# Optimization experiments

Measured on AMD Instinct MI355X. Metric: run time of the kernel, lower is better.

Reference implementation:

```python
import math
import jax, jax.numpy as jnp
from jax import lax

D_MODEL = 1024
BATCH = 8
SEQ = 2048
DEPTH = 4

CHUNK = 64
Q_BLOCK = 128
N_MEM = 256
EPS = 1e-6
F32 = jnp.float32

GLA_HEADS = 4
GLA_DK = 32
GLA_DV = 64
GLA_GATE_RANK = 16
GLA_GATE_TAU = 16.0
GLA_QK = GLA_HEADS * GLA_DK
GLA_V = GLA_HEADS * GLA_DV
S5_GROUPS = 16
S5_GROUP_CH = 16
S5_STATE = 64
S5_WIDTH = S5_GROUPS * S5_GROUP_CH
S5_DT_MIN = 1e-3
S5_DT_MAX = 1e-1
FOX_HEADS = 8
FOX_DH = 64
FOX_W = FOX_HEADS * FOX_DH
XA_HEADS = 4
XA_DH = D_MODEL // XA_HEADS
D_FF = 2816
N_BRANCH = 3
IN_SIZES = (GLA_QK, GLA_QK, GLA_V, GLA_V, GLA_GATE_RANK, S5_WIDTH, FOX_W, FOX_W, FOX_W, FOX_HEADS, N_BRANCH * D_MODEL)
D_IN = GLA_QK + GLA_QK + GLA_V + GLA_V + GLA_GATE_RANK + S5_WIDTH + 3 * FOX_W + FOX_HEADS + N_BRANCH * D_MODEL


def rms_norm(x, g):
    xf = x.astype(F32)
    y = xf * lax.rsqrt(jnp.mean(xf * xf, axis=-1, keepdims=True) + EPS)
    return (y * g.astype(F32)).astype(x.dtype)


def swiglu(h, w_gu, w_down):
    gate, up = jnp.split(h @ w_gu, 2, axis=-1)
    return (jax.nn.silu(gate) * up) @ w_down


def split_cols(p, sizes):
    outs, off = [], 0
    for s in sizes:
        outs.append(p[..., off:off + s])
        off += s
    return outs


def gla_chunked(q, k, v, log_a):
    b, l, h, dk = q.shape
    dv = v.shape[-1]
    n = l // CHUNK

    def to_chunks(t):
        return t.astype(F32).reshape(b, n, CHUNK, h, t.shape[-1]).transpose(0, 3, 1, 2, 4)

    qc = to_chunks(q) * (dk ** -0.5)
    kc = to_chunks(k)
    vc = to_chunks(v)
    g = jnp.cumsum(to_chunks(log_a), axis=3)
    g_last = g[:, :, :, -1:, :]
    eg, ieg = jnp.exp(g), jnp.exp(-g)
    q_fwd = qc * eg
    a_fwd = jnp.einsum('bhnid,bhnjd->bhnij', q_fwd, kc * ieg)
    a_bwd = jnp.einsum('bhnid,bhnjd->bhnij', qc * ieg, kc * eg)
    lower = jnp.tril(jnp.ones((CHUNK, CHUNK), dtype=bool))
    attn = jnp.where(lower, a_fwd, a_bwd)
    o_intra = jnp.einsum('bhnij,bhnje->bhnie', attn, vc)
    ds = jnp.einsum('bhncd,bhnce->nbhde', kc * jnp.exp(g_last - g), vc)
    decay = jnp.exp(g_last[:, :, :, 0, :]).transpose(2, 0, 1, 3)

    def step(s, inp):
        d, dsn = inp
        return d[..., None] * s + dsn, s

    _, s_prev = lax.scan(step, jnp.zeros((b, h, dk, dv), F32), (decay, ds))
    o_inter = jnp.einsum('bhncd,nbhde->bhnce', q_fwd, s_prev)
    o = (o_intra + o_inter).transpose(0, 2, 3, 1, 4).reshape(b, l, h, dv)
    return o.astype(v.dtype)


def s5_ssm(u, a_re, a_im, log_dt, b_re, b_im, c_re, c_im, d_skip):
    bsz, l, _ = u.shape
    uf = u.astype(F32).reshape(bsz, l, S5_GROUPS, S5_GROUP_CH)
    lam_re = jnp.minimum(a_re.astype(F32), -1e-4)
    lam_im = a_im.astype(F32)
    dt = jnp.exp(log_dt.astype(F32))[:, None]
    mag = jnp.exp(lam_re * dt)
    ab_re = mag * jnp.cos(lam_im * dt)
    ab_im = mag * jnp.sin(lam_im * dt)
    den = lam_re * lam_re + lam_im * lam_im
    z_re = ((ab_re - 1.0) * lam_re + ab_im * lam_im) / den
    z_im = (ab_im * lam_re - (ab_re - 1.0) * lam_im) / den
    br, bi = b_re.astype(F32), b_im.astype(F32)
    bb_re = z_re[..., None] * br - z_im[..., None] * bi
    bb_im = z_re[..., None] * bi + z_im[..., None] * br
    bu_re = jnp.einsum('gph,blgh->blgp', bb_re, uf)
    bu_im = jnp.einsum('gph,blgh->blgp', bb_im, uf)

    def combine(e1, e2):
        a1r, a1i, b1r, b1i = e1
        a2r, a2i, b2r, b2i = e2
        return (a2r * a1r - a2i * a1i, a2r * a1i + a2i * a1r,
                a2r * b1r - a2i * b1i + b2r, a2r * b1i + a2i * b1r + b2i)

    shp = bu_re.shape
    _, _, x_re, x_im = lax.associative_scan(
        combine, (jnp.broadcast_to(ab_re, shp), jnp.broadcast_to(ab_im, shp), bu_re, bu_im), axis=1)
    y = (jnp.einsum('ghp,blgp->blgh', c_re.astype(F32), x_re)
         - jnp.einsum('ghp,blgp->blgh', c_im.astype(F32), x_im))
    y = y + d_skip.astype(F32).reshape(S5_GROUPS, S5_GROUP_CH) * uf
    return y.reshape(bsz, l, S5_WIDTH).astype(u.dtype)


def forgetting_attention(q, k, v, log_f):
    b, l, h, dh = q.shape
    fcum = jnp.cumsum(log_f, axis=1).transpose(0, 2, 1)
    qh, kh, vh = (t.transpose(0, 2, 1, 3) for t in (q, k, v))
    scale = dh ** -0.5
    neg = jnp.finfo(F32).min
    outs = []
    for i in range(l // Q_BLOCK):
        s0, s1 = i * Q_BLOCK, (i + 1) * Q_BLOCK
        logits = (jnp.einsum('bhqd,bhkd->bhqk', qh[:, :, s0:s1], kh[:, :, :s1]).astype(F32) * scale
                  + fcum[:, :, s0:s1, None] - fcum[:, :, None, :s1])
        mask = (s0 + jnp.arange(Q_BLOCK))[:, None] >= jnp.arange(s1)[None, :]
        p = jax.nn.softmax(jnp.where(mask, logits, neg), axis=-1)
        outs.append(jnp.einsum('bhqk,bhkd->bhqd', p.astype(vh.dtype), vh[:, :, :s1]))
    o = jnp.concatenate(outs, axis=2)
    return o.transpose(0, 2, 1, 3).reshape(b, l, h * dh)


def hybrid_mixer(h, w_in, gla_gate_w, gla_gate_b, gla_norm_g, w_gla_up,
                 s5_a_re, s5_a_im, s5_log_dt, s5_b_re, s5_b_im, s5_c_re, s5_c_im, s5_d,
                 s5_glu_w, s5_glu_b, w_s5_up, fox_f_b, w_fox_up, w_mix_out):
    b, l, _ = h.shape
    (gq, gk, gv, gr, gdown, su, fq, fk, fv, ff, gates) = split_cols(h @ w_in, IN_SIZES)
    log_a = jax.nn.log_sigmoid((gdown @ gla_gate_w + gla_gate_b).astype(F32)) / GLA_GATE_TAU
    o = gla_chunked(gq.reshape(b, l, GLA_HEADS, GLA_DK), gk.reshape(b, l, GLA_HEADS, GLA_DK),
                    gv.reshape(b, l, GLA_HEADS, GLA_DV), log_a.reshape(b, l, GLA_HEADS, GLA_DK))
    o = rms_norm(o, gla_norm_g.reshape(GLA_HEADS, GLA_DV)).reshape(b, l, GLA_V)
    gla_out = (o * jax.nn.silu(gr)) @ w_gla_up
    y = jax.nn.gelu(s5_ssm(su, s5_a_re, s5_a_im, s5_log_dt, s5_b_re, s5_b_im, s5_c_re, s5_c_im, s5_d))
    s5_out = (y * jax.nn.sigmoid(y @ s5_glu_w + s5_glu_b)) @ w_s5_up
    log_f = jax.nn.log_sigmoid(ff.astype(F32) + fox_f_b.astype(F32))
    fo = forgetting_attention(fq.reshape(b, l, FOX_HEADS, FOX_DH), fk.reshape(b, l, FOX_HEADS, FOX_DH),
                              fv.reshape(b, l, FOX_HEADS, FOX_DH), log_f)
    fox_out = fo @ w_fox_up
    g = jax.nn.sigmoid(gates.reshape(b, l, N_BRANCH, D_MODEL))
    mix = g[:, :, 0] * gla_out + g[:, :, 1] * s5_out + g[:, :, 2] * fox_out
    return mix @ w_mix_out


def memory_cross_attention(h, mem_n, w_q, w_kv, w_o):
    b, l, _ = h.shape
    m = mem_n.shape[1]
    q = (h @ w_q).reshape(b, l, XA_HEADS, XA_DH)
    k, v = jnp.split(mem_n @ w_kv, 2, axis=-1)
    k = k.reshape(b, m, XA_HEADS, XA_DH)
    v = v.reshape(b, m, XA_HEADS, XA_DH)
    logits = jnp.einsum('blhd,bmhd->bhlm', q, k).astype(F32) * (XA_DH ** -0.5)
    p = jax.nn.softmax(logits, axis=-1)
    o = jnp.einsum('bhlm,bmhd->blhd', p.astype(v.dtype), v).reshape(b, l, D_MODEL)
    return o @ w_o


def _normal(key, shape, scale):
    return jax.random.normal(key, shape, F32) * scale


def _gain(key, shape):
    return 1.0 + 0.02 * jax.random.normal(key, shape, F32)


def setup_inputs(seed: int = 0) -> dict:
    key = jax.random.key(seed)
    ks = list(jax.random.split(key, 48))
    L, D, P, G, HC = DEPTH, D_MODEL, S5_STATE, S5_GROUPS, S5_GROUP_CH
    inp = {}
    inp['x'] = _normal(ks[0], (BATCH, SEQ, D), 1.0)
    inp['mem'] = _normal(ks[1], (BATCH, N_MEM, D), 1.0)
    inp['ffn1_pre_g'] = _gain(ks[2], (L, D))
    inp['ffn1_w_gu'] = _normal(ks[3], (L, D, 2 * D_FF), D ** -0.5)
    inp['ffn1_w_down'] = _normal(ks[4], (L, D_FF, D), D_FF ** -0.5)
    inp['ffn1_post_g'] = _gain(ks[5], (L, D))
    inp['mix_pre_g'] = _gain(ks[6], (L, D))
    inp['w_in'] = _normal(ks[7], (L, D, D_IN), D ** -0.5)
    inp['gla_gate_w'] = _normal(ks[8], (L, GLA_GATE_RANK, GLA_QK), GLA_GATE_RANK ** -0.5)
    inp['gla_gate_b'] = _normal(ks[9], (L, GLA_QK), 0.1)
    inp['gla_norm_g'] = _gain(ks[10], (L, GLA_V))
    inp['w_gla_up'] = _normal(ks[11], (L, GLA_V, D), GLA_V ** -0.5)
    inp['s5_a_re'] = -0.5 + _normal(ks[12], (L, G, P), 0.01)
    inp['s5_a_im'] = jnp.pi * jnp.arange(P, dtype=F32) + _normal(ks[13], (L, G, P), 0.01)
    inp['s5_log_dt'] = jax.random.uniform(ks[14], (L, G), F32, math.log(S5_DT_MIN), math.log(S5_DT_MAX))
    inp['s5_b_re'] = _normal(ks[15], (L, G, P, HC), (HC ** -0.5) * math.sqrt(0.5))
    inp['s5_b_im'] = _normal(ks[16], (L, G, P, HC), (HC ** -0.5) * math.sqrt(0.5))
    inp['s5_c_re'] = _normal(ks[17], (L, G, HC, P), (P ** -0.5) * math.sqrt(0.5))
    inp['s5_c_im'] = _normal(ks[18], (L, G, HC, P), (P ** -0.5) * math.sqrt(0.5))
    inp['s5_d'] = _normal(ks[19], (L, S5_WIDTH), 1.0)
    inp['s5_glu_w'] = _normal(ks[20], (L, S5_WIDTH, S5_WIDTH), S5_WIDTH ** -0.5)
    inp['s5_glu_b'] = _normal(ks[21], (L, S5_WIDTH), 0.01)
    inp['w_s5_up'] = _normal(ks[22], (L, S5_WIDTH, D), S5_WIDTH ** -0.5)
    inp['fox_f_b'] = 2.0 + _normal(ks[23], (L, FOX_HEADS), 0.1)
    inp['w_fox_up'] = _normal(ks[24], (L, FOX_W, D), FOX_W ** -0.5)
    inp['w_mix_out'] = _normal(ks[25], (L, D, D), D ** -0.5)
    inp['mix_post_g'] = _gain(ks[26], (L, D))
    inp['xa_pre_g'] = _gain(ks[27], (L, D))
    inp['xa_mem_g'] = _gain(ks[28], (L, D))
    inp['xa_w_q'] = _normal(ks[29], (L, D, D), D ** -0.5)
    inp['xa_w_kv'] = _normal(ks[30], (L, D, 2 * D), D ** -0.5)
    inp['xa_w_o'] = _normal(ks[31], (L, D, D), D ** -0.5)
    inp['xa_post_g'] = _gain(ks[32], (L, D))
    inp['ffn2_pre_g'] = _gain(ks[33], (L, D))
    inp['ffn2_w_gu'] = _normal(ks[34], (L, D, 2 * D_FF), D ** -0.5)
    inp['ffn2_w_down'] = _normal(ks[35], (L, D_FF, D), D_FF ** -0.5)
    inp['ffn2_post_g'] = _gain(ks[36], (L, D))
    return inp


def reference(x, mem, ffn1_pre_g, ffn1_w_gu, ffn1_w_down, ffn1_post_g,
              mix_pre_g, w_in, gla_gate_w, gla_gate_b, gla_norm_g, w_gla_up,
              s5_a_re, s5_a_im, s5_log_dt, s5_b_re, s5_b_im, s5_c_re, s5_c_im, s5_d,
              s5_glu_w, s5_glu_b, w_s5_up, fox_f_b, w_fox_up, w_mix_out, mix_post_g,
              xa_pre_g, xa_mem_g, xa_w_q, xa_w_kv, xa_w_o, xa_post_g,
              ffn2_pre_g, ffn2_w_gu, ffn2_w_down, ffn2_post_g):
    for l in range(DEPTH):
        h = rms_norm(x, ffn1_pre_g[l])
        x = x + 0.5 * rms_norm(swiglu(h, ffn1_w_gu[l], ffn1_w_down[l]), ffn1_post_g[l])
        h = rms_norm(x, mix_pre_g[l])
# ... rest of the reference not shown
```

## Files before the change

kernel.hip:

```cpp
#include <hip/hip_runtime.h>
#include <hip/hip_cooperative_groups.h>
#include <cstdio>
#include <cstdint>
namespace cg = cooperative_groups;
namespace pg8 {
#define PG8_LAS __attribute__((address_space(3)))
typedef unsigned short bf16_t;
typedef short bf16x8 __attribute__((ext_vector_type(8)));
typedef float f32x4 __attribute__((ext_vector_type(4)));
typedef unsigned u32x4 __attribute__((ext_vector_type(4)));
constexpr int BM = 256, BK = 64, HALF = 128, HTB = HALF * BK * 2  , STAGE_BYTES = 8 * HTB, NXCD = 8, WGM = 8;

__host__ __device__ __forceinline__ int lds_byte(int r, int c) { const int st = (r >> 4) * 2 + (c >> 5), rr = r & 15, cc = c & 31, ob = rr * 64 + cc * 2; return st * 1024 + (ob ^ (((ob >> 9) & 1) << 5)); }
__host__ __device__ __forceinline__ void stage_rc(int b, int& R, int& C) { const int st = b / 1024, sb = b % 1024, swz = sb ^ (((sb >> 9) & 1) << 5); R = (st >> 1) * 16 + swz / 64; C = (st & 1) * 32 + (swz % 64) / 2; }
__host__ __device__ __forceinline__ int perm32(int rho) { const int n = rho >> 4, i = rho & 15; return 8 * (i >> 2) + 4 * n + (i & 3); }

struct Unit { int pm, pn; };
struct Gemm { const bf16_t* A; const bf16_t* Bt; int M, N, K; };

struct StaticOrder {
    int nM, nN, nwg, G, c;
    __host__ __device__ void init(int M, int N, int G_, int c_) { nM = M / BM; nN = N / BM; nwg = nM * nN; G = G_; c = c_; }
    __host__ __device__ bool next(int i, Unit& u) const {
        const long L = (long)i * G + c; if (L >= nwg) return false;
        int wgid = (int)L; { const int q = nwg / NXCD, r = nwg % NXCD, xcd = wgid % NXCD, off = wgid / NXCD; wgid = (xcd < r ? xcd * (q + 1) : r * (q + 1) + (xcd - r) * q) + off; }
        const int nig = WGM * nN, gid = wgid / nig, fm = gid * WGM, gsz = (nM - fm) < WGM ? (nM - fm) : WGM;
        u.pm = fm + ((wgid % nig) % gsz); u.pn = (wgid % nig) / gsz; return true;
    }
    __device__ __forceinline__ void a_ready(const Unit&) const {}
    __device__ __forceinline__ void done(const Unit&) const {}
};

__device__ __forceinline__ unsigned cvt_pk_bf16(float lo, float hi) { unsigned r; asm volatile("v_cvt_pk_bf16_f32 %0, %1, %2" : "=v"(r) : "v"(lo), "v"(hi)); return r; }
typedef float f32x2 __attribute__((ext_vector_type(2)));
typedef unsigned u32x2 __attribute__((ext_vector_type(2)));
__device__ __forceinline__ float fast_sigmoid(float x) { return __builtin_amdgcn_rcpf(1.0f + __expf(-x)); }
__device__ __forceinline__ float bf_lo(unsigned w) { return __uint_as_float(w << 16); }
__device__ __forceinline__ float bf_hi(unsigned w) { return __uint_as_float(w & 0xffff0000u); }
struct EpiBf16 {
    static constexpr bool PERM = true, AFTER_DRAIN = false;
    bf16_t* O; int ldc;
    __device__ __forceinline__ void operator()(const f32x4 (&acc)[2][2][4][2], const Unit& u, int wr, int wc, int fr, int fq) const {
        const int row0 = u.pm * BM + wr * 64 + fr; const int col0 = u.pn * BM + wc * 32 + 8 * fq;
#pragma unroll
        for (int ai = 0; ai < 2; ++ai)
#pragma unroll
            for (int m = 0; m < 4; ++m) { bf16_t* rowp = O + (size_t)(row0 + ai * HALF + m * 16) * ldc + col0;
#pragma unroll
                for (int bj = 0; bj < 2; ++bj) { const f32x4 v0 = acc[ai][bj][m][0], v1 = acc[ai][bj][m][1];
                    u32x4 w; w.x = cvt_pk_bf16(v0[0], v0[1]); w.y = cvt_pk_bf16(v0[2], v0[3]); w.z = cvt_pk_bf16(v1[0], v1[1]); w.w = cvt_pk_bf16(v1[2], v1[3]);
                    *(u32x4*)(rowp + bj * HALF) = w; } }
    }
};
struct EpiSwiGLU {
    static constexpr bool PERM = true, AFTER_DRAIN = false;
    bf16_t* O; int ldc;
    __device__ __forceinline__ void operator()(const f32x4 (&acc)[2][2][4][2], const Unit& u, int wr, int wc, int fr, int fq) const {
        const int row0 = u.pm * BM + wr * 64 + fr; const int col0 = u.pn * HALF + wc * 32 + 8 * fq;
#pragma unroll
        for (int ai = 0; ai < 2; ++ai)
#pragma unroll
            for (int m = 0; m < 4; ++m) { bf16_t* rowp = O + (size_t)(row0 + ai * HALF + m * 16) * ldc + col0;
                float r[8];
#pragma unroll
                for (int n = 0; n < 2; ++n)
#pragma unroll
                    for (int j = 0; j < 4; ++j) { const float g = acc[ai][0][m][n][j], up = acc[ai][1][m][n][j]; r[n * 4 + j] = g * fast_sigmoid(g) * up; }
                u32x4 w; w.x = cvt_pk_bf16(r[0], r[1]); w.y = cvt_pk_bf16(r[2], r[3]); w.z = cvt_pk_bf16(r[4], r[5]); w.w = cvt_pk_bf16(r[6], r[7]);
                *(u32x4*)rowp = w; }
    }
};
struct EpiF32 {
    static constexpr bool PERM = false, AFTER_DRAIN = false;
    float* O; int ldc;
    __device__ __forceinline__ void operator()(const f32x4 (&acc)[2][2][4][2], const Unit& u, int wr, int wc, int fr, int fq) const {
        const int row0 = u.pm * BM + wr * 64 + fr; const int col0 = u.pn * BM + wc * 32 + 4 * fq;
#pragma unroll
        for (int ai = 0; ai < 2; ++ai)
#pragma unroll
            for (int m = 0; m < 4; ++m) { float* rowp = O + (size_t)(row0 + ai * HALF + m * 16) * ldc + col0;
#pragma unroll
                for (int bj = 0; bj < 2; ++bj)
#pragma unroll
                    for (int n = 0; n < 2; ++n) *(f32x4*)(rowp + bj * HALF + n * 16) = acc[ai][bj][m][n]; }
    }
};
template <int MODE> struct EpiMerge {
    static constexpr bool PERM = false, AFTER_DRAIN = false;
    float* F; bf16_t* B; const bf16_t* G; int ldg;
    __device__ __forceinline__ void operator()(const f32x4 (&acc)[2][2][4][2], const Unit& u, int wr, int wc, int fr, int fq) const {
        const int row0 = u.pm * BM + wr * 64 + fr; const int col0 = u.pn * BM + wc * 32 + 4 * fq;
#pragma unroll
        for (int ai = 0; ai < 2; ++ai)
#pragma unroll
            for (int m = 0; m < 4; ++m) { const size_t row = (size_t)(row0 + ai * HALF + m * 16);
#pragma unroll
                for (int bj = 0; bj < 2; ++bj)
#pragma unroll
                    for (int n = 0; n < 2; ++n) { const int c = col0 + bj * HALF + n * 16;
                        const u32x2 gw = *(const u32x2*)(G + row * ldg + c);
                        f32x4 s; s[0] = fast_sigmoid(bf_lo(gw.x)); s[1] = fast_sigmoid(bf_hi(gw.x)); s[2] = fast_sigmoid(bf_lo(gw.y)); s[3] = fast_sigmoid(bf_hi(gw.y));
                        f32x4 v = s * acc[ai][bj][m][n];
                        float* fp = F + row * 1024 + c;
                        if (MODE >= 1) v += *(const f32x4*)fp;
                        if (MODE <= 1) *(f32x4*)fp = v;
                        else { u32x2 w; w.x = cvt_pk_bf16(v[0], v[1]); w.y = cvt_pk_bf16(v[2], v[3]); *(u32x2*)(B + row * 1024 + c) = w; } } }
    }
};

template <int MODE> struct EpiBf16VT {
    static constexpr bool PERM = true, AFTER_DRAIN = false;
    bf16_t* O; int ldc; bf16_t* VT;
    __device__ __forceinline__ void operator()(const f32x4 (&acc)[2][2][4][2], const Unit& u, int wr, int wc, int fr, int fq) const {
        const int row0 = u.pm * BM + wr * 64 + fr; const int col0 = u.pn * BM + wc * 32 + 8 * fq;
        const bool tr = MODE == 0 ? (u.pn == 8 || u.pn == 9) : (u.pn >= 4);
        if (!tr) {
#pragma unroll
            for (int ai = 0; ai < 2; ++ai)
#pragma unroll
                for (int m = 0; m < 4; ++m) { bf16_t* rowp = O + (size_t)(row0 + ai * HALF + m * 16) * ldc + col0;
#pragma unroll
                    for (int bj = 0; bj < 2; ++bj) { const f32x4 v0 = acc[ai][bj][m][0], v1 = acc[ai][bj][m][1];
                        u32x4 w; w.x = cvt_pk_bf16(v0[0], v0[1]); w.y = cvt_pk_bf16(v0[2], v0[3]); w.z = cvt_pk_bf16(v1[0], v1[1]); w.w = cvt_pk_bf16(v1[2], v1[3]);
                        *(u32x4*)(rowp + bj * HALF) = w; } }
        } else {
            bf16_t* vp; int sbj, sn, sj;
            if (MODE == 0) { vp = VT + ((size_t)((((u.pm * BM) >> 11) * 8 + (u.pn - 8) * 4 + (wc >> 1)) * 64 + (wc & 1) * 32 + 8 * fq)) * 2048 + ((u.pm * BM) & 2047) + wr * 64 + fr; sbj = 2 * 64 * 2048; sn = 4 * 2048; sj = 2048; }
            else           { vp = VT + ((size_t)((u.pm * 4 + (u.pn - 4)) * 256 + wc * 32 + 8 * fq)) * 256 + wr * 64 + fr; sbj = 128 * 256; sn = 4 * 256; sj = 256; }
#pragma unroll
            for (int ai = 0; ai < 2; ++ai)
#pragma unroll
                for (int m = 0; m < 4; ++m)
#pragma unroll
                    for (int bj = 0; bj < 2; ++bj)
#pragma unroll
                        for (int n = 0; n < 2; ++n) { bf16_t* q = vp + bj * sbj + n * sn + ai * HALF + m * 16;
                            const unsigned w0 = cvt_pk_bf16(acc[ai][bj][m][n][0], acc[ai][bj][m][n][1]), w1 = cvt_pk_bf16(acc[ai][bj][m][n][2], acc[ai][bj][m][n][3]);
                            q[0] = (bf16_t)(w0 & 0xffffu); q[sj] = (bf16_t)(w0 >> 16); q[2 * sj] = (bf16_t)(w1 & 0xffffu); q[3 * sj] = (bf16_t)(w1 >> 16); }
        }
    }
};
template <class Epi, class Sched, bool ALIGN_EPI = false, bool SP2 = false>
__device__ __forceinline__ void gemm_phase(PG8_LAS unsigned char* lds, const Gemm g, const Sched& S, const Epi& E, const int tid) {
    const int wid = __builtin_amdgcn_readfirstlane(tid >> 6), lane = tid & 63, wr = wid >> 2, wc = wid & 3, fr = lane & 15, fq = lane >> 4;
    const int K = g.K, nt = K / BK;
    unsigned voffA[2], voffB[2];
#pragma unroll
    for (int i = 0; i < 2; ++i) { int R, C; stage_rc(tid * 16 + i * 8192, R, C); const int Rb = Epi::PERM ? ((R & ~31) + perm32(R & 31)) : R;
        voffA[i] = (unsigned)(R * K + C) * 2u; voffB[i] = (unsigned)(Rb * K + C) * 2u; }
    const size_t kstep = (size_t)(BK * 2);
    const size_t hstep = (size_t)HALF * K * 2;
    const size_t tstep = 2 * hstep;
    const unsigned ldsw = (unsigned)wid * 1024u;
    const int aoff = lds_byte(wr * 64 + fr, fq * 8), boff = lds_byte(wc * 32 + fr, fq * 8);
#define PG8_SA(b, h) (((b) * 2 + (h)) * HTB)
#define PG8_SB(b, h) ((4 + (b) * 2 + (h)) * HTB)
#define PG8_STAGE(bufoff, gbase, voff) do { _Pragma("unroll") for (int _i = 0; _i < 2; ++_i) \
        __builtin_amdgcn_global_load_lds((const unsigned*)((const char*)(gbase) + (voff)[_i]), (PG8_LAS unsigned*)(lds + (bufoff) + ldsw + _i * 8192), 16, 0, 0); } while (0)
#define PG8_LDA(dst, b, h) do { _Pragma("unroll") for (int m = 0; m < 4; ++m) _Pragma("unroll") for (int k = 0; k < 2; ++k) dst[m][k] = *(const PG8_LAS bf16x8*)(lds + PG8_SA(b, h) + aoff + m * 2048 + k * 1024); } while (0)
#define PG8_LDB(dst, b, h) do { _Pragma("unroll") for (int n = 0; n < 2; ++n) _Pragma("unroll") for (int k = 0; k < 2; ++k) dst[n][k] = *(const PG8_LAS bf16x8*)(lds + PG8_SB(b, h) + boff + n * 2048 + k * 1024); } while (0)
#define PG8_MMA(ai, bj, At, Bt) do { __builtin_amdgcn_s_setprio(1); _Pragma("unroll") for (int m = 0; m < 4; ++m) _Pragma("unroll") for (int n = 0; n < 2; ++n) _Pragma("unroll") for (int k = 0; k < 2; ++k) \
        acc[ai][bj][m][n] = __builtin_amdgcn_mfma_f32_16x16x32_bf16(Bt[n][k], At[m][k], acc[ai][bj][m][n], 0, 0, 0); __builtin_amdgcn_s_setprio(0); } while (0)
#define PG8_WAIT_V(n) asm volatile("s_waitcnt vmcnt(" #n ")" ::: "memory")
#define PG8_WAIT_L(n) asm volatile("s_waitcnt lgkmcnt(" #n ")" ::: "memory")
#define PG8_BAR __builtin_amdgcn_s_barrier()
#define PG8_SCHED __builtin_amdgcn_sched_barrier(0)
    Unit cur, nxt; int ui = 0;
    if (!S.next(0, cur)) return;
    f32x4 acc[2][2][4][2];
#pragma unroll
    for (int a = 0; a < 2; ++a)
#pragma unroll
        for (int b = 0; b < 2; ++b)
#pragma unroll
            for (int m = 0; m < 4; ++m)
#pragma unroll
                for (int n = 0; n < 2; ++n) acc[a][b][m][n] = (f32x4){0.f, 0.f, 0.f, 0.f};
    bf16x8 At[4][2], B0[2][2], B1[2][2];
    const char* cA = (const char*)g.A + (size_t)cur.pm * tstep; const char* cB = (const char*)g.Bt + (size_t)cur.pn * tstep;
    S.a_ready(cur);
    if constexpr (SP2) {
        PG8_STAGE(PG8_SB(0, 0), cB, voffB); PG8_STAGE(PG8_SB(0, 1), cB + hstep, voffB); PG8_STAGE(PG8_SA(0, 0), cA, voffA); PG8_STAGE(PG8_SA(0, 1), cA + hstep, voffA);
        if (wr == 1) PG8_BAR;
        PG8_WAIT_V(2); PG8_BAR;
        PG8_STAGE(PG8_SB(1, 0), cB + kstep, voffB); PG8_STAGE(PG8_SA(1, 0), cA + kstep, voffA); PG8_STAGE(PG8_SB(1, 1), cB + hstep + kstep, voffB);
        PG8_WAIT_V(6); PG8_BAR;
    } else {
        PG8_STAGE(PG8_SB(0, 0), cB, voffB); PG8_STAGE(PG8_SA(0, 0), cA, voffA); PG8_STAGE(PG8_SB(0, 1), cB + hstep, voffB); PG8_STAGE(PG8_SA(0, 1), cA + hstep, voffA);
        if (wr == 1) PG8_BAR;
// ... 636 lines not shown
    char* sb = lds + slot * 52480;
    bf16* QFb = (bf16*)sb; bf16* QIb = QFb + 2560; bf16* KIb = QIb + 2560; bf16* KEb = KIb + 2560;
    bf16* Vt = (bf16*)(sb + 20480); bf16* ATb = (bf16*)(sb + 29696); bf16* SPt = (bf16*)(sb + 38912); float* Gs = (float*)(sb + 44032);
    float* GD = (float*)(lds + 104960);
    __syncthreads();
    if (tid < 128) { const int tt = tid >> 1, hf = tid & 1; const v4u w = *(const v4u*)(P + (size_t)(row0 + tt) * LDP + PC_GD + 8 * hf); float* d = GD + tt * 16 + 8 * hf;
        d[0] = bflo(w.x); d[1] = bfhi(w.x); d[2] = bflo(w.y); d[3] = bfhi(w.y); d[4] = bflo(w.z); d[5] = bfhi(w.z); d[6] = bflo(w.w); d[7] = bfhi(w.w); }
    for (int hp = 0; hp < 2; ++hp) {
        const int h = 2 * hp + slot;
        const bf16* prow = P + (size_t)(row0 + t) * LDP;
        const v4u qw = *(const v4u*)(prow + PC_GQ + h * 32 + 8 * c4);
        const v4u kw = *(const v4u*)(prow + PC_GK + h * 32 + 8 * c4);
        { const v4u v0 = *(const v4u*)(prow + PC_GV + h * 64 + 16 * c4), v1 = *(const v4u*)(prow + PC_GV + h * 64 + 16 * c4 + 8);
          bf16* vt = Vt + (16 * c4) * 72 + t;
          vt[0 * 72] = (bf16)(v0.x & 0xffffu); vt[1 * 72] = (bf16)(v0.x >> 16); vt[2 * 72] = (bf16)(v0.y & 0xffffu); vt[3 * 72] = (bf16)(v0.y >> 16);
          vt[4 * 72] = (bf16)(v0.z & 0xffffu); vt[5 * 72] = (bf16)(v0.z >> 16); vt[6 * 72] = (bf16)(v0.w & 0xffffu); vt[7 * 72] = (bf16)(v0.w >> 16);
          vt[8 * 72] = (bf16)(v1.x & 0xffffu); vt[9 * 72] = (bf16)(v1.x >> 16); vt[10 * 72] = (bf16)(v1.y & 0xffffu); vt[11 * 72] = (bf16)(v1.y >> 16);
          vt[12 * 72] = (bf16)(v1.z & 0xffffu); vt[13 * 72] = (bf16)(v1.z >> 16); vt[14 * 72] = (bf16)(v1.w & 0xffffu); vt[15 * 72] = (bf16)(v1.w >> 16); }
        __syncthreads();
#pragma unroll
        for (int i = 0; i < 8; ++i) { const int d = 8 * c4 + i; float z = gbias[h * 32 + d];
#pragma unroll
            for (int r = 0; r < 16; ++r) z += GD[t * 16 + r] * gw[r * 128 + h * 32 + d];
            Gs[t * 33 + d] = logsig(z) * (1.0f / 16.0f); }
        __syncthreads();
        if (st < 32) { float v[64];
#pragma unroll
            for (int tt = 0; tt < 64; ++tt) v[tt] = Gs[tt * 33 + st];
#pragma unroll
            for (int tt = 1; tt < 64; ++tt) v[tt] += v[tt - 1];
#pragma unroll
            for (int tt = 0; tt < 64; ++tt) Gs[tt * 33 + st] = v[tt]; }
        __syncthreads();
        { const float qv[8] = {bflo(qw.x), bfhi(qw.x), bflo(qw.y), bfhi(qw.y), bflo(qw.z), bfhi(qw.z), bflo(qw.w), bfhi(qw.w)};
          const float kv[8] = {bflo(kw.x), bfhi(kw.x), bflo(kw.y), bfhi(kw.y), bflo(kw.z), bfhi(kw.z), bflo(kw.w), bfhi(kw.w)};
          float qf[8], qi[8], ki[8], ke[8];
#pragma unroll
          for (int i = 0; i < 8; ++i) { const float g = Gs[t * 33 + 8 * c4 + i]; const float eg = expf(g), ieg = expf(-g); const float q = qv[i] * 0.17677669529663687f;
              qf[i] = q * eg; qi[i] = q * ieg; ki[i] = kv[i] * ieg; ke[i] = kv[i] * eg; }
          v4u w;
          w.x = pk2(qf[0], qf[1]); w.y = pk2(qf[2], qf[3]); w.z = pk2(qf[4], qf[5]); w.w = pk2(qf[6], qf[7]); *(v4u*)(QFb + t * 40 + 8 * c4) = w;
          w.x = pk2(qi[0], qi[1]); w.y = pk2(qi[2], qi[3]); w.z = pk2(qi[4], qi[5]); w.w = pk2(qi[6], qi[7]); *(v4u*)(QIb + t * 40 + 8 * c4) = w;
          w.x = pk2(ki[0], ki[1]); w.y = pk2(ki[2], ki[3]); w.z = pk2(ki[4], ki[5]); w.w = pk2(ki[6], ki[7]); *(v4u*)(KIb + t * 40 + 8 * c4) = w;
          w.x = pk2(ke[0], ke[1]); w.y = pk2(ke[2], ke[3]); w.z = pk2(ke[4], ke[5]); w.w = pk2(ke[6], ke[7]); *(v4u*)(KEb + t * 40 + 8 * c4) = w; }
        { const int idx8 = st * 8, d = idx8 >> 6, e0 = idx8 & 63; f32x4 S0 = (f32x4){0.f, 0.f, 0.f, 0.f}, S1 = S0;
          const float* base = DS + (size_t)((b * 4 + h) * 32) * 2048 + idx8; const float* decb = DEC + (size_t)((b * 4 + h) * 32) * 32 + d;
          for (int m0 = 0; m0 < n; m0 += 4) { f32x4 va[4], vb[4]; float dd[4];
#pragma unroll
              for (int j = 0; j < 4; ++j) { const bool ok = (m0 + j) < n; const int mi = ok ? (m0 + j) : 0; va[j] = *(const f32x4*)(base + (size_t)mi * 2048); vb[j] = *(const f32x4*)(base + (size_t)mi * 2048 + 4); dd[j] = decb[mi * 32];
                  if (!ok) { va[j] = (f32x4){0.f, 0.f, 0.f, 0.f}; vb[j] = va[j]; dd[j] = 1.0f; } }
#pragma unroll
              for (int j = 0; j < 4; ++j) { S0 = S0 * dd[j] + va[j]; S1 = S1 * dd[j] + vb[j]; } }
#pragma unroll
          for (int i = 0; i < 4; ++i) { SPt[(e0 + i) * 40 + d] = (bf16)f2bf(S0[i]); SPt[(e0 + 4 + i) * 40 + d] = (bf16)f2bf(S1[i]); } }
        __syncthreads();
        { const bf16x8 aqf = *(const bf16x8*)(QFb + (16 * wr + li) * 40 + 8 * qd), aqi = *(const bf16x8*)(QIb + (16 * wr + li) * 40 + 8 * qd);
#pragma unroll
          for (int cb = 0; cb < 4; ++cb) { const bf16x8 bki = *(const bf16x8*)(KIb + (16 * cb + li) * 40 + 8 * qd), bke = *(const bf16x8*)(KEb + (16 * cb + li) * 40 + 8 * qd);
              const f32x4 z4 = (f32x4){0.f, 0.f, 0.f, 0.f};
              const f32x4 af = __builtin_amdgcn_mfma_f32_16x16x32_bf16(aqf, bki, z4, 0, 0, 0), ab = __builtin_amdgcn_mfma_f32_16x16x32_bf16(aqi, bke, z4, 0, 0, 0);
#pragma unroll
              for (int r = 0; r < 4; ++r) { const int i = 16 * wr + 4 * qd + r, j = 16 * cb + li; ATb[i * 72 + j] = (bf16)f2bf(j <= i ? af[r] : ab[r]); } }
          LDS_WAIT();
          f32x4 oa[4];
#pragma unroll
          for (int cb = 0; cb < 4; ++cb) { oa[cb] = (f32x4){0.f, 0.f, 0.f, 0.f};
#pragma unroll
              for (int ks = 0; ks < 2; ++ks) { const bf16x8 a = *(const bf16x8*)(ATb + (16 * wr + li) * 72 + 32 * ks + 8 * qd), bv = *(const bf16x8*)(Vt + (16 * cb + li) * 72 + 32 * ks + 8 * qd);
                  oa[cb] = __builtin_amdgcn_mfma_f32_16x16x32_bf16(a, bv, oa[cb], 0, 0, 0); }
              const bf16x8 bs = *(const bf16x8*)(SPt + (16 * cb + li) * 40 + 8 * qd);
              oa[cb] = __builtin_amdgcn_mfma_f32_16x16x32_bf16(aqf, bs, oa[cb], 0, 0, 0); }
#pragma unroll
          for (int r = 0; r < 4; ++r) { float ss = (oa[0][r] * oa[0][r] + oa[1][r] * oa[1][r]) + (oa[2][r] * oa[2][r] + oa[3][r] * oa[3][r]);
              ss += __shfl_xor(ss, 1); ss += __shfl_xor(ss, 2); ss += __shfl_xor(ss, 4); ss += __shfl_xor(ss, 8);
              const float rs = 1.0f / sqrtf(ss * (1.0f / 64.0f) + EPS);
              const int i = 16 * wr + 4 * qd + r;
#pragma unroll
              for (int cb = 0; cb < 4; ++cb) { const int e = 16 * cb + li; const float gg = bf2f(P[(size_t)(row0 + i) * LDP + PC_GR + h * 64 + e]);
                  const float o = oa[cb][r] * rs * gn[h * 64 + e] * gg * sigmoidf_(gg);
                  BRG[(size_t)(row0 + i) * 256 + h * 64 + e] = (bf16)f2bf(o); } } }
        __syncthreads();
    }
}
__device__ __forceinline__ void gsync(unsigned char* wsb, unsigned G, int wave_s) {
    unsigned char* wl_ = wsb; asm volatile("" : "+s"(wl_)); unsigned* ctr = (unsigned*)(wl_ + 1024);
    int ln_; asm volatile("v_mbcnt_lo_u32_b32 %0, -1, 0\n\tv_mbcnt_hi_u32_b32 %0, -1, %0" : "=v"(ln_));
    const bool leader = (wave_s == 0) && (ln_ == 0);
    asm volatile("s_waitcnt vmcnt(0)" ::: "memory");
    __syncthreads();
    if (leader) {
        __builtin_amdgcn_fence(__ATOMIC_RELEASE, "agent");
        asm volatile("s_waitcnt vmcnt(0)" ::: "memory");
        const unsigned old = __hip_atomic_fetch_add(ctr, 1u, __ATOMIC_RELAXED, __HIP_MEMORY_SCOPE_AGENT);
        const unsigned want = (old | (G - 1u)) + 1u;
        while (__hip_atomic_load(ctr, __ATOMIC_RELAXED, __HIP_MEMORY_SCOPE_AGENT) < want) __builtin_amdgcn_s_sleep(2);
        __builtin_amdgcn_fence(__ATOMIC_ACQUIRE, "agent");
        asm volatile("s_waitcnt vmcnt(0)" ::: "memory");
    }
    __syncthreads();
}
__global__ void __launch_bounds__(NTHR, 2) fwd_mega(Params p) {
    extern __shared__ __attribute__((aligned(16))) unsigned char lds_raw[];
    char* lds = (char*)lds_raw;
    PG8_LAS unsigned char* ldsg = (PG8_LAS unsigned char*)lds_raw;
    cg::grid_group grid = cg::this_grid();
    constexpr int G = 256; const int bid = blockIdx.x;
    const int wave_s = __builtin_amdgcn_readfirstlane(threadIdx.x >> 6);
    const int NGW = G * NWAVES;
#define TIDS() int tid; { int ln_; asm volatile("v_mbcnt_lo_u32_b32 %0, -1, 0\n\tv_mbcnt_hi_u32_b32 %0, -1, %0" : "=v"(ln_)); tid = wave_s * 64 + ln_; } const int lane = tid & 63, wave = __builtin_amdgcn_readfirstlane(tid >> 6), gw = bid * NWAVES + wave; (void)lane; (void)gw
    if (threadIdx.x < 38) ((const float**)p.ws)[threadIdx.x] = threadIdx.x < 37 ? p.in[threadIdx.x] : (const float*)p.out;
    if (bid == 0 && threadIdx.x >= 64 && threadIdx.x < 128) ((unsigned*)(p.ws + 1024))[threadIdx.x - 64] = 0u;
    grid.sync();
#define PTRS() unsigned char* ws = p.ws; asm volatile("" : "+s"(ws)); const float* const* tab = (const float* const*)ws; (void)tab
#define GSYNC() gsync(p.ws, 256u, wave_s)
#define Wb ((bf16*)(ws + WS_W))
#define P ((bf16*)(ws + WS_P))
#define ACT ((bf16*)(ws + WS_P))
#define H ((bf16*)(ws + WS_H))
#define Y ((float*)(ws + WS_Y))
#define YB ((bf16*)(ws + WS_Y))
#define BRG ((bf16*)(ws + WS_BRG))
#define BRS ((bf16*)(ws + WS_BRS))
#define BRF ((bf16*)(ws + WS_BRF))
#define MIXB ((bf16*)(ws + WS_MIXB))
#define Qb ((bf16*)(ws + WS_Q))
#define XO ((bf16*)(ws + WS_XO))
#define KV ((bf16*)(ws + WS_KV))
#define MEMN ((bf16*)(ws + WS_MEMN))
#define X ((float*)tab[37])

#define GEMM(EpiT, epi, Ap, Bp, Mv, Nv, Kv) do { pg8::Gemm g_{(const pg8::bf16_t*)(Ap), (const pg8::bf16_t*)(Bp), (Mv), (Nv), (Kv)}; int bid_ = bid; const int G_ = G; asm volatile("" : "+s"(bid_)); pg8::StaticOrder S_; S_.init((Mv), (Nv), G_, bid_); \
        TIDS(); pg8::gemm_phase<EpiT, pg8::StaticOrder, true, true>(ldsg, g_, S_, epi, tid); __syncthreads(); } while (0)

    { PTRS(); TIDS();
#if EN_CONV
      convert_weights(ws, tab, 0, lds, gw, NGW, wave, lane);
      s5_prep(ws, tab, 0, bid * NTHR + tid, G * NTHR);
#if REP_CONV > 1
      convert_weights(ws, tab, 0, lds, gw, NGW, wave, lane);
#endif
#endif
      rowop<false, false, true>(tab[1], nullptr, nullptr, nullptr, 0.f, tab[28], MEMN, MMEM, gw, NGW, lane);
      rowop<false, true, true>(tab[0], X, nullptr, nullptr, 0.f, tab[2], H, MTOK, gw, NGW, lane); }
    GSYNC();

    for (int l = 0; l < DEPTH; ++l) {
        { PTRS(); pg8::EpiSwiGLU e{ACT, DFF}; GEMM(pg8::EpiSwiGLU, e, H, Wb + WO_GU1, MTOK, 5632, 1024); }
#if REP_GU > 1
        { PTRS(); pg8::EpiSwiGLU e{ACT, DFF}; GEMM(pg8::EpiSwiGLU, e, H, Wb + WO_GU1, MTOK, 5632, 1024); }
#endif
        GSYNC();
        { PTRS(); pg8::EpiBf16 e{YB, DM}; GEMM(pg8::EpiBf16, e, ACT, Wb + WO_DOWN1, MTOK, 1024, DFF); }
#if REP_DOWN > 1
        { PTRS(); pg8::EpiBf16 e{YB, DM}; GEMM(pg8::EpiBf16, e, ACT, Wb + WO_DOWN1, MTOK, 1024, DFF); }
#endif
        GSYNC();
        { PTRS(); TIDS(); rowop<true, true, true>(X, X, YB, tab[5] + l * DM, 0.5f, tab[6] + l * DM, H, MTOK, gw, NGW, lane); }
#if REP_ROW
        { PTRS(); TIDS(); rowop<true, true, true>(X, (float*)(ws + WS_P), YB, tab[5] + l * DM, 0.5f, tab[6] + l * DM, (bf16*)(ws + WS_P + 64 * MiB), MTOK, gw, NGW, lane); }
#endif
        GSYNC();
        { PTRS(); pg8::EpiBf16VT<0> e{P, LDP, (bf16*)(ws + WS_VT)}; GEMM(pg8::EpiBf16VT<0>, e, H, Wb + WO_IN, MTOK, LDP, 1024); }
#if REP_IN > 1
        { PTRS(); pg8::EpiBf16VT<0> e{P, LDP, (bf16*)(ws + WS_VT)}; GEMM(pg8::EpiBf16VT<0>, e, H, Wb + WO_IN, MTOK, LDP, 1024); }
#endif
        { PTRS(); pg8::EpiBf16VT<1> e{KV, 2048, (bf16*)(ws + WS_VTX)}; GEMM(pg8::EpiBf16VT<1>, e, MEMN, Wb + WO_KV, MMEM, 2048, 1024); }
#if REP_IN > 1
        { PTRS(); pg8::EpiBf16VT<1> e{KV, 2048, (bf16*)(ws + WS_VTX)}; GEMM(pg8::EpiBf16VT<1>, e, MEMN, Wb + WO_KV, MMEM, 2048, 1024); }
#endif
        GSYNC();
        for (int rep_ = 0; rep_ < REP_MIXA; ++rep_) {
#if EN_S5A
        for (int r2_ = 0; r2_ < REP_S5A; ++r2_) { PTRS(); TIDS(); s5_passA(ws, tab, lds, gw, NGW, wave, lane); }
#endif
#if EN_GLAA
        for (int r2_ = 0; r2_ < REP_GLAA; ++r2_) { PTRS(); TIDS(); for (int u = bid; u < 256; u += G) gla_passA(ws, tab, l, lds, u, tid); }
#endif
#if EN_FOX
        for (int r2_ = 0; r2_ < REP_FOX; ++r2_) { PTRS(); TIDS();
          for (int pr = bid; pr < 512; pr += G) {
            const int bh = pr >> 3, pp = pr & 7, b = bh >> 3, h = bh & 7;
            float* Fc = (float*)(lds + 24576); float* red = (float*)(lds + 24576 + 8192);
            __syncthreads();
            fox_cumsum(P, b, h, tab[23][l * 8 + h], Fc, red, tid);
            for (int hf = 0; hf < 2; ++hf) { const int qb = hf ? 15 - pp : pp;
                const size_t rq = (size_t)(b * SEQ + qb * 128);
                attn_unit<64, true>(lds, P + rq * LDP + PC_FQ + h * 64, LDP, P + (size_t)(b * SEQ) * LDP + PC_FK + h * 64, LDP, (const bf16*)(ws + WS_VT) + (size_t)((b * 8 + h) * 64) * 2048, 2048,
                                    BRF + rq * 512 + h * 64, 512, qb * 128, 2 * qb + 2, 2 * qb, Fc, 0.125f, tid); }
          } }
#endif
        }
        GSYNC();
        for (int rep_ = 0; rep_ < REP_MIXC; ++rep_) {
#if EN_S5C
        for (int r2_ = 0; r2_ < REP_S5C; ++r2_) { PTRS(); TIDS(); for (int u = bid; u < 256; u += G) s5_passC(ws, tab, l, lds, u, tid); }
#endif
#if EN_GLAC
        for (int r2_ = 0; r2_ < REP_GLAC; ++r2_) { PTRS(); TIDS(); for (int u = bid; u < 256; u += G) gla_passC_mfma(ws, tab, l, lds, u, tid); }
#endif
        }
        GSYNC();
        { PTRS(); pg8::EpiMerge<0> e{Y, MIXB, P + PC_GATE, LDP}; GEMM(pg8::EpiMerge<0>, e, BRG, Wb + WO_GLAUP, MTOK, 1024, 256); }
        { PTRS(); pg8::EpiMerge<1> e{Y, MIXB, P + PC_GATE + 1024, LDP}; GEMM(pg8::EpiMerge<1>, e, BRS, Wb + WO_S5UP, MTOK, 1024, 256); }
        { PTRS(); pg8::EpiMerge<2> e{Y, MIXB, P + PC_GATE + 2048, LDP}; GEMM(pg8::EpiMerge<2>, e, BRF, Wb + WO_FOXUP, MTOK, 1024, 512); }
#if REP_MERGE > 1
        { PTRS(); pg8::EpiMerge<0> e{Y, MIXB, P + PC_GATE, LDP}; GEMM(pg8::EpiMerge<0>, e, BRG, Wb + WO_GLAUP, MTOK, 1024, 256); }
        { PTRS(); pg8::EpiMerge<1> e{Y, MIXB, P + PC_GATE + 1024, LDP}; GEMM(pg8::EpiMerge<1>, e, BRS, Wb + WO_S5UP, MTOK, 1024, 256); }
        { PTRS(); pg8::EpiMerge<2> e{Y, MIXB, P + PC_GATE + 2048, LDP}; GEMM(pg8::EpiMerge<2>, e, BRF, Wb + WO_FOXUP, MTOK, 1024, 512); }
#endif
        GSYNC();
        { PTRS(); pg8::EpiBf16 e{YB, DM}; GEMM(pg8::EpiBf16, e, MIXB, Wb + WO_MIXOUT, MTOK, 1024, 1024); }
#if REP_SQ > 1
        { PTRS(); pg8::EpiBf16 e{YB, DM}; GEMM(pg8::EpiBf16, e, MIXB, Wb + WO_MIXOUT, MTOK, 1024, 1024); }
#endif
        GSYNC();
        { PTRS(); TIDS(); rowop<true, true, true>(X, X, YB, tab[26] + l * DM, 1.0f, tab[27] + l * DM, H, MTOK, gw, NGW, lane); }
#if REP_ROW
        { PTRS(); TIDS(); rowop<true, true, true>(X, (float*)(ws + WS_P), YB, tab[26] + l * DM, 1.0f, tab[27] + l * DM, (bf16*)(ws + WS_P + 64 * MiB), MTOK, gw, NGW, lane); }
#endif
        GSYNC();
        { PTRS(); pg8::EpiBf16 e{Qb, DM}; GEMM(pg8::EpiBf16, e, H, Wb + WO_Q, MTOK, 1024, 1024); }
#if REP_SQ > 1
        { PTRS(); pg8::EpiBf16 e{Qb, DM}; GEMM(pg8::EpiBf16, e, H, Wb + WO_Q, MTOK, 1024, 1024); }
#endif
        GSYNC();
#if EN_XA
        for (int rep_ = 0; rep_ < REP_XA; ++rep_)
        { PTRS(); TIDS();
          for (int u = bid; u < 512; u += G) { const int qb = u & 15, hd = (u >> 4) & 3, b = u >> 6;
            const size_t rq = (size_t)(b * SEQ + qb * 128);
            attn_unit<256, false>(lds, Qb + rq * DM + hd * 256, DM, KV + (size_t)(b * NMEM) * 2048 + hd * 256, 2048, (const bf16*)(ws + WS_VTX) + (size_t)((b * 4 + hd) * 256) * 256, 256,
                                  XO + rq * DM + hd * 256, DM, 0, 4, 0, nullptr, 0.0625f, tid); } }
#endif
        GSYNC();
        { PTRS(); pg8::EpiBf16 e{YB, DM}; GEMM(pg8::EpiBf16, e, XO, Wb + WO_O, MTOK, 1024, 1024); }
#if REP_SQ > 1
        { PTRS(); pg8::EpiBf16 e{YB, DM}; GEMM(pg8::EpiBf16, e, XO, Wb + WO_O, MTOK, 1024, 1024); }
#endif
        GSYNC();
        { PTRS(); TIDS(); rowop<true, true, true>(X, X, YB, tab[32] + l * DM, 1.0f, tab[33] + l * DM, H, MTOK, gw, NGW, lane); }
#if REP_ROW
        { PTRS(); TIDS(); rowop<true, true, true>(X, (float*)(ws + WS_P), YB, tab[32] + l * DM, 1.0f, tab[33] + l * DM, (bf16*)(ws + WS_P + 64 * MiB), MTOK, gw, NGW, lane); }
#endif
        GSYNC();
        { PTRS(); pg8::EpiSwiGLU e{ACT, DFF}; GEMM(pg8::EpiSwiGLU, e, H, Wb + WO_GU2, MTOK, 5632, 1024); }
#if REP_GU > 1
        { PTRS(); pg8::EpiSwiGLU e{ACT, DFF}; GEMM(pg8::EpiSwiGLU, e, H, Wb + WO_GU2, MTOK, 5632, 1024); }
#endif
        GSYNC();
        { PTRS(); pg8::EpiBf16 e{YB, DM}; GEMM(pg8::EpiBf16, e, ACT, Wb + WO_DOWN2, MTOK, 1024, DFF); }
#if REP_DOWN > 1
        { PTRS(); pg8::EpiBf16 e{YB, DM}; GEMM(pg8::EpiBf16, e, ACT, Wb + WO_DOWN2, MTOK, 1024, DFF); }
#endif
        GSYNC();
        if (l + 1 < DEPTH) {
            { PTRS(); TIDS(); rowop<true, true, true>(X, X, YB, tab[36] + l * DM, 0.5f, tab[2] + (l + 1) * DM, H, MTOK, gw, NGW, lane); }
#if REP_ROW
            { PTRS(); TIDS(); rowop<true, true, true>(X, (float*)(ws + WS_P), YB, tab[36] + l * DM, 0.5f, tab[2] + (l + 1) * DM, (bf16*)(ws + WS_P + 64 * MiB), MTOK, gw, NGW, lane); }
#endif
            __syncthreads();
            { PTRS(); TIDS();
#if EN_CONV
              convert_weights(ws, tab, l + 1, lds, gw, NGW, wave, lane);
              s5_prep(ws, tab, l + 1, bid * NTHR + tid, G * NTHR);
#if REP_CONV > 1
              convert_weights(ws, tab, l + 1, lds, gw, NGW, wave, lane);
#endif
#endif
              rowop<false, false, true>(tab[1], nullptr, nullptr, nullptr, 0.f, tab[28] + (l + 1) * DM, MEMN, MMEM, gw, NGW, lane); }
            GSYNC();
        } else {
            { PTRS(); TIDS(); rowop<true, true, false>(X, X, YB, tab[36] + l * DM, 0.5f, nullptr, nullptr, MTOK, gw, NGW, lane); }
        }
    }
}

extern "C" void kernel_launch(void* const* d_in, const int* in_sizes, int n_in, void* d_out, int out_size, void* d_ws, size_t ws_size, hipStream_t stream) {
    static int grid = 0;
    if (grid == 0) {
        if (n_in != 37 || out_size != MTOK * DM || ws_size < WS_END) { fprintf(stderr, "kernel_launch: unexpected shapes (n_in %d out %d ws %zu need %zu)\n", n_in, out_size, ws_size, (size_t)WS_END); grid = -1; return; }
        int dev = 0, cus = 0, per_cu = 0;
        hipGetDevice(&dev); hipDeviceGetAttribute(&cus, hipDeviceAttributeMultiprocessorCount, dev);
        if (hipFuncSetAttribute((const void*)fwd_mega, hipFuncAttributeMaxDynamicSharedMemorySize, LDS_BYTES) != hipSuccess) { fprintf(stderr, "kernel_launch: hipFuncSetAttribute failed\n"); grid = -1; return; }
        hipOccupancyMaxActiveBlocksPerMultiprocessor(&per_cu, (const void*)fwd_mega, NTHR, LDS_BYTES);
        (void)hipGetLastError();
        if (per_cu < 1) { fprintf(stderr, "kernel_launch: occupancy query says %d blocks/CU\n", per_cu); }
        if (cus < 256) { fprintf(stderr, "kernel_launch: needs 256 CUs, device has %d\n", cus); grid = -1; return; }
        grid = 256;
    }
    if (grid < 0) return;
    Params p{};
// ... 7 lines not shown
```

Before: 7.082 ms.

## Replace flat grid barrier with hierarchical per-XCD barrier; store merge partials in bf16

Replaces the single-counter grid barrier with a two-level barrier. Blocks first meet on a per-XCD counter, then one leader per XCD meets on a top-level counter. The goal is less contention on one atomic across chiplets, at the cost of more complex barrier logic, a spin timeout fallback, and a startup census of blocks per XCD. The merge epilogue also keeps its running partial sums in bf16 instead of fp32, halving that buffer's traffic but adding rounding between the three branch accumulations.

```diff
diff --git a/kernel.hip b/kernel.hip
--- a/kernel.hip
+++ b/kernel.hip
@@ -87,7 +87,7 @@
 };
 template <int MODE> struct EpiMerge {
     static constexpr bool PERM = false, AFTER_DRAIN = false;
-    float* F; bf16_t* B; const bf16_t* G; int ldg;
+    bf16_t* F; bf16_t* B; const bf16_t* G; int ldg;
     __device__ __forceinline__ void operator()(const f32x4 (&acc)[2][2][4][2], const Unit& u, int wr, int wc, int fr, int fq) const {
         const int row0 = u.pm * BM + wr * 64 + fr; const int col0 = u.pn * BM + wc * 32 + 4 * fq;
 #pragma unroll
@@ -101,10 +101,10 @@
                         const u32x2 gw = *(const u32x2*)(G + row * ldg + c);
                         f32x4 s; s[0] = fast_sigmoid(bf_lo(gw.x)); s[1] = fast_sigmoid(bf_hi(gw.x)); s[2] = fast_sigmoid(bf_lo(gw.y)); s[3] = fast_sigmoid(bf_hi(gw.y));
                         f32x4 v = s * acc[ai][bj][m][n];
-                        float* fp = F + row * 1024 + c;
-                        if (MODE >= 1) v += *(const f32x4*)fp;
-                        if (MODE <= 1) *(f32x4*)fp = v;
-                        else { u32x2 w; w.x = cvt_pk_bf16(v[0], v[1]); w.y = cvt_pk_bf16(v[2], v[3]); *(u32x2*)(B + row * 1024 + c) = w; } } }
+                        bf16_t* fp = F + row * 1024 + c;
+                        if (MODE >= 1) { const u32x2 pw = *(const u32x2*)fp; v[0] += bf_lo(pw.x); v[1] += bf_hi(pw.x); v[2] += bf_lo(pw.y); v[3] += bf_hi(pw.y); }
+                        u32x2 w; w.x = cvt_pk_bf16(v[0], v[1]); w.y = cvt_pk_bf16(v[2], v[3]);
+                        if (MODE <= 1) *(u32x2*)fp = w; else *(u32x2*)(B + row * 1024 + c) = w; } }
     }
 };
 
@@ -907,6 +907,76 @@
         __syncthreads();
     }
 }
+#define XB_TMO      128
+#define XB_XCNT(j)  (256  + 64 * (j))
+#define XB_XSUB(j)  (1280 + 64 * (j))
+#define XB_XGEN(j)  (2304 + 64 * (j))
+#define XB_TOP      3328
+#define XB_TOPGEN   3392
+#define XCD_BAR_WORDS 3456
+#define XB_SPIN_CAP (1u << 18)
+
+__device__ __forceinline__ unsigned xb_ld(unsigned* p)              { return __hip_atomic_load(p, __ATOMIC_RELAXED, __HIP_MEMORY_SCOPE_AGENT); }
+__device__ __forceinline__ unsigned xb_add(unsigned* p, unsigned v) { return __hip_atomic_fetch_add(p, v, __ATOMIC_RELAXED, __HIP_MEMORY_SCOPE_AGENT); }
+__device__ __forceinline__ unsigned xb_xcc_id() { return (unsigned)__builtin_amdgcn_s_getreg((3 << 11) | 20) & 0xFu; }
+#define XB_SPIN(cond, bar) do { unsigned _sp = 0; while (cond) { __builtin_amdgcn_s_sleep(1); \
+    if ((++_sp & 255u) == 0u) { if (xb_ld(&(bar)[XB_TMO])) break; if (_sp > XB_SPIN_CAP) { atomicAdd(&(bar)[XB_TMO], 1u); break; } } } } while (0)
+
+struct XcdBarrier {
+    unsigned* bar; unsigned x;
+    volatile LAS unsigned* st;
+};
+
+__device__ __forceinline__ XcdBarrier xcd_barrier_post(unsigned* bar, volatile LAS unsigned* st) {
+    XcdBarrier b; b.bar = bar; b.x = xb_xcc_id(); b.st = st;
+    if (threadIdx.x == 0) (void)xb_add(&bar[XB_XCNT(b.x)], 1u);
+    return b;
+}
+__device__ __forceinline__ void xcd_barrier_complete(unsigned* bar, unsigned x, unsigned& nloc, unsigned& nx) {
+    const unsigned G = gridDim.x * gridDim.y * gridDim.z;
+    unsigned sum, cnt, mine, sp = 0u;
+    for (;;) {
+        sum = 0u; cnt = 0u; mine = 0u;
+#pragma unroll
+        for (unsigned j = 0; j < 16; ++j) { const unsigned c = xb_ld(&bar[XB_XCNT(j)]); sum += c; cnt += (c > 0u) ? 1u : 0u; mine = (j == x) ? c : mine; }
+        if (sum == G) break;
+        __builtin_amdgcn_s_sleep(1);
+        if ((++sp & 255u) == 0u) { if (xb_ld(&bar[XB_TMO])) break; if (sp > XB_SPIN_CAP) { atomicAdd(&bar[XB_TMO], 1u); break; } }
+    }
+    nloc = mine > 0u ? mine : 1u; nx = cnt > 0u ? cnt : 1u;
+}
+
+
+__device__ __forceinline__ void xsync(unsigned char* wsb, int wave_s, volatile LAS unsigned* st) {
+    unsigned char* wl_ = wsb; asm volatile("" : "+s"(wl_)); unsigned* bar = (unsigned*)(wl_ + 4096);
+    int ln_; asm volatile("v_mbcnt_lo_u32_b32 %0, -1, 0\n\tv_mbcnt_hi_u32_b32 %0, -1, %0" : "=v"(ln_));
+    asm volatile("s_waitcnt vmcnt(0)" ::: "memory");
+    __syncthreads();
+    if (wave_s == 0 && ln_ == 0) {
+        __builtin_amdgcn_s_waitcnt(0);
+        const unsigned x = xb_xcc_id();
+        unsigned nloc = st[0], nx = st[1];
+        if (nloc == 0u) { xcd_barrier_complete(bar, x, nloc, nx); st[0] = nloc; st[1] = nx; }
+        const unsigned old = xb_add(&bar[XB_XSUB(x)], 1u);
+        const unsigned gen = old / nloc;
+        if (old + 1u == (gen + 1u) * nloc) {
+            __builtin_amdgcn_fence(__ATOMIC_RELEASE, "agent");
+            asm volatile("s_waitcnt vmcnt(0)" ::: "memory");
+            const unsigned og = xb_add(&bar[XB_TOP], 1u);
+            const unsigned tg = og / nx;
+            if (og + 1u == (tg + 1u) * nx) xb_add(&bar[XB_TOPGEN], 1u);
+            else XB_SPIN(xb_ld(&bar[XB_TOPGEN]) == tg, bar);
+            __builtin_amdgcn_fence(__ATOMIC_ACQUIRE, "agent");
+            xb_add(&bar[XB_XGEN(x)], 1u);
+            asm volatile("s_waitcnt vmcnt(0)" ::: "memory");
+        } else {
+            XB_SPIN(xb_ld(&bar[XB_XGEN(x)]) == gen, bar);
+            __builtin_amdgcn_fence(__ATOMIC_ACQUIRE, "agent");
+            asm volatile("s_waitcnt vmcnt(0)" ::: "memory");
+        }
+    }
+    __syncthreads();
+}
 __device__ __forceinline__ void gsync(unsigned char* wsb, unsigned G, int wave_s) {
     unsigned char* wl_ = wsb; asm volatile("" : "+s"(wl_)); unsigned* ctr = (unsigned*)(wl_ + 1024);
     int ln_; asm volatile("v_mbcnt_lo_u32_b32 %0, -1, 0\n\tv_mbcnt_hi_u32_b32 %0, -1, %0" : "=v"(ln_));
@@ -934,10 +1004,12 @@
     const int NGW = G * NWAVES;
 #define TIDS() int tid; { int ln_; asm volatile("v_mbcnt_lo_u32_b32 %0, -1, 0\n\tv_mbcnt_hi_u32_b32 %0, -1, %0" : "=v"(ln_)); tid = wave_s * 64 + ln_; } const int lane = tid & 63, wave = __builtin_amdgcn_readfirstlane(tid >> 6), gw = bid * NWAVES + wave; (void)lane; (void)gw
     if (threadIdx.x < 38) ((const float**)p.ws)[threadIdx.x] = threadIdx.x < 37 ? p.in[threadIdx.x] : (const float*)p.out;
-    if (bid == 0 && threadIdx.x >= 64 && threadIdx.x < 128) ((unsigned*)(p.ws + 1024))[threadIdx.x - 64] = 0u;
+    if (bid == 0) for (int i = threadIdx.x; i < XCD_BAR_WORDS; i += NTHR) ((unsigned*)(p.ws + 4096))[i] = 0u;
+    if (threadIdx.x < 4) ((volatile LAS unsigned*)(ldsg + 147440))[threadIdx.x] = 0u;
     grid.sync();
+    if (threadIdx.x == 0) (void)xb_add(&((unsigned*)(p.ws + 4096))[XB_XCNT(xb_xcc_id())], 1u);
 #define PTRS() unsigned char* ws = p.ws; asm volatile("" : "+s"(ws)); const float* const* tab = (const float* const*)ws; (void)tab
-#define GSYNC() gsync(p.ws, 256u, wave_s)
+#define GSYNC() xsync(p.ws, wave_s, (volatile LAS unsigned*)(ldsg + 147440))
 #define Wb ((bf16*)(ws + WS_W))
 #define P ((bf16*)(ws + WS_P))
 #define ACT ((bf16*)(ws + WS_P))
@@ -1025,13 +1097,13 @@
 #endif
         }
         GSYNC();
-        { PTRS(); pg8::EpiMerge<0> e{Y, MIXB, P + PC_GATE, LDP}; GEMM(pg8::EpiMerge<0>, e, BRG, Wb + WO_GLAUP, MTOK, 1024, 256); }
-        { PTRS(); pg8::EpiMerge<1> e{Y, MIXB, P + PC_GATE + 1024, LDP}; GEMM(pg8::EpiMerge<1>, e, BRS, Wb + WO_S5UP, MTOK, 1024, 256); }
-        { PTRS(); pg8::EpiMerge<2> e{Y, MIXB, P + PC_GATE + 2048, LDP}; GEMM(pg8::EpiMerge<2>, e, BRF, Wb + WO_FOXUP, MTOK, 1024, 512); }
+        { PTRS(); pg8::EpiMerge<0> e{YB, MIXB, P + PC_GATE, LDP}; GEMM(pg8::EpiMerge<0>, e, BRG, Wb + WO_GLAUP, MTOK, 1024, 256); }
+        { PTRS(); pg8::EpiMerge<1> e{YB, MIXB, P + PC_GATE + 1024, LDP}; GEMM(pg8::EpiMerge<1>, e, BRS, Wb + WO_S5UP, MTOK, 1024, 256); }
+        { PTRS(); pg8::EpiMerge<2> e{YB, MIXB, P + PC_GATE + 2048, LDP}; GEMM(pg8::EpiMerge<2>, e, BRF, Wb + WO_FOXUP, MTOK, 1024, 512); }
 #if REP_MERGE > 1
-        { PTRS(); pg8::EpiMerge<0> e{Y, MIXB, P + PC_GATE, LDP}; GEMM(pg8::EpiMerge<0>, e, BRG, Wb + WO_GLAUP, MTOK, 1024, 256); }
-        { PTRS(); pg8::EpiMerge<1> e{Y, MIXB, P + PC_GATE + 1024, LDP}; GEMM(pg8::EpiMerge<1>, e, BRS, Wb + WO_S5UP, MTOK, 1024, 256); }
-        { PTRS(); pg8::EpiMerge<2> e{Y, MIXB, P + PC_GATE + 2048, LDP}; GEMM(pg8::EpiMerge<2>, e, BRF, Wb + WO_FOXUP, MTOK, 1024, 512); }
+        { PTRS(); pg8::EpiMerge<0> e{YB, MIXB, P + PC_GATE, LDP}; GEMM(pg8::EpiMerge<0>, e, BRG, Wb + WO_GLAUP, MTOK, 1024, 256); }
+        { PTRS(); pg8::EpiMerge<1> e{YB, MIXB, P + PC_GATE + 1024, LDP}; GEMM(pg8::EpiMerge<1>, e, BRS, Wb + WO_S5UP, MTOK, 1024, 256); }
+        { PTRS(); pg8::EpiMerge<2> e{YB, MIXB, P + PC_GATE + 2048, LDP}; GEMM(pg8::EpiMerge<2>, e, BRF, Wb + WO_FOXUP, MTOK, 1024, 512); }
 #endif
         GSYNC();
         { PTRS(); pg8::EpiBf16 e{YB, DM}; GEMM(pg8::EpiBf16, e, MIXB, Wb + WO_MIXOUT, MTOK, 1024, 1024); }
```

Result: faster. 6.432 ms (-9.2%).
